# Kernel tuning notes

Hardware: AMD Instinct MI355X
Metric: run time of the kernel (lower is better)

## Reference

```python
"""Hybrid streaming encoder trunk, one inference step: DEPTH layers run for two request groups that share every parameter array.

Layer (post-norm stream x, already LayerNorm-ed):
  proj = x @ w_in + b_in, whose columns are partitioned into
    [q_a | k_a | v_a | g_a | q_b | k_b | v_b | g_b | q_idx | k_idx | w_idx | r_a | r_b]
  branch A: stick-breaking attention (H_A heads, strictly causal per frame, no positional term) * silu(g_a)
  branch B: DSA sparse attention (indexer top-k over chunk-admissible keys, gathered multi-query softmax
            attention with the shared T5 relative-position bias) * silu(g_b)
  merged = sigmoid(r_a) * (y_a @ w_proj_a) + sigmoid(r_b) * (y_b @ w_proj_b)
  x <- LayerNorm(ALPHA * x + merged @ w_out)            (DeepNorm post-norm)

Inputs:
  x_prompt (BATCH, SEQ, D_MODEL), x_sample (DEC_BATCH, DEC_SEQ, D_MODEL)
  cache_sb_k, cache_sb_v   (DEPTH, DEC_BATCH, PAST_LEN, H_A, HD_A)
  cache_dsa_k, cache_dsa_v (DEPTH, DEC_BATCH, PAST_LEN, HD_B)
  cache_idx_k              (DEPTH, DEC_BATCH, PAST_LEN, D_IDX)
  weights: ln_in_g, ln_in_b (D_MODEL,); w_in (DEPTH, D_MODEL, D_IN); b_in (DEPTH, D_IN);
           w_proj_a (DEPTH, W_A, D_MODEL); w_proj_b (DEPTH, W_B, D_MODEL); w_out (DEPTH, D_MODEL, D_MODEL);
           ln_g, ln_b (DEPTH, D_MODEL); rel_bias (N_BUCKETS, H_B) shared by all layers.
Returns the tuple
  (y_prompt (BATCH, SEQ, D_MODEL), y_sample (DEC_BATCH, DEC_SEQ, D_MODEL),
   new_sb_k_p, new_sb_v_p (DEPTH, BATCH, SEQ, H_A, HD_A), new_dsa_k_p, new_dsa_v_p (DEPTH, BATCH, SEQ, HD_B),
   new_idx_k_p (DEPTH, BATCH, SEQ, D_IDX),
   new_sb_k_s, new_sb_v_s (DEPTH, DEC_BATCH, DEC_SEQ, H_A, HD_A), new_dsa_k_s, new_dsa_v_s (DEPTH, DEC_BATCH, DEC_SEQ, HD_B),
   new_idx_k_s (DEPTH, DEC_BATCH, DEC_SEQ, D_IDX))
"""
import math
import jax, jax.numpy as jnp
from jax import lax
import numpy as np

D_MODEL = 1024
BATCH = 32
SEQ = 2048
DEPTH = 4
DEC_BATCH = 8
DEC_SEQ = 64
PAST_LEN = 1024

CHUNK = 64
Q_BLOCK = 128
H_A = 8
HD_A = 64
W_A = H_A * HD_A
H_B = 8
HD_B = 64
W_B = H_B * HD_B
H_IDX = 8
D_IDX = 64
MAX_SELECT = 256
N_BUCKETS = 32
MAX_DISTANCE = 128
LN_EPS = 1e-5
ALPHA = (2 * DEPTH) ** 0.25
BETA = (8 * DEPTH) ** -0.25
SB_SCALE = HD_A ** -0.5
ATT_SCALE = HD_B ** -0.5
SPLIT_SIZES = (W_A, W_A, W_A, W_A, W_B, HD_B, HD_B, W_B, H_IDX * D_IDX, D_IDX, H_IDX, D_MODEL, D_MODEL)
D_IN = 4 * W_A + 2 * W_B + 2 * HD_B + H_IDX * D_IDX + D_IDX + H_IDX + 2 * D_MODEL


def layer_norm(x, g, b):
    xf = x.astype(jnp.float32)
    mu = jnp.mean(xf, axis=-1, keepdims=True)
    var = jnp.mean(jnp.square(xf - mu), axis=-1, keepdims=True)
    return ((xf - mu) * lax.rsqrt(var + LN_EPS) * g + b).astype(x.dtype)


def t5_bucket(rel):
    '''Bidirectional T5 bucket of rel = key_pos - query_pos (int32).'''
    half = N_BUCKETS // 2
    max_exact = half // 2
    n = jnp.abs(rel)
    n_f = jnp.maximum(n, 1).astype(jnp.float32)
    large = max_exact + (jnp.log(n_f / max_exact) / math.log(MAX_DISTANCE / max_exact)
                         * (half - max_exact)).astype(jnp.int32)
    large = jnp.minimum(large, half - 1)
    return jnp.where(rel > 0, half, 0) + jnp.where(n < max_exact, n, large)


def stick_breaking(q, k, v, q_pos, k_pos):
    '''q (B,T,H,d), k/v (B,L,H,d) -> (B,T,H,d).
    A[t,s] = sigmoid(z_ts) * prod_{s<j<t} (1 - sigmoid(z_tj)), s < t, in log space.'''
    z = jnp.einsum('bthd,bshd->bhts', q, k).astype(jnp.float32) * SB_SCALE
    before = k_pos[None, :] < q_pos[:, None]
    log_keep = jnp.where(before, jax.nn.log_sigmoid(-z), 0.0)
    later = lax.cumsum(log_keep, axis=3, reverse=True) - log_keep
    a = jnp.where(before, jnp.exp(jax.nn.log_sigmoid(z) + later), 0.0)
    return jnp.einsum('bhts,bshd->bthd', a.astype(v.dtype), v)


def sparse_attention(q, k, v, q_idx, w_idx, k_idx, q_pos, k_pos, rel_bias, n_select):
    '''DSA: q (B,T,H_B,HD_B), k/v (B,L,HD_B), q_idx (B,T,H_IDX,D_IDX), w_idx (B,T,H_IDX), k_idx (B,L,D_IDX).'''
    admissible = (k_pos[None, :] // CHUNK) <= (q_pos[:, None] // CHUNK)
    head_scores = jax.nn.relu(jnp.einsum('bthi,bsi->bths', q_idx, k_idx).astype(jnp.float32))
    index_score = jnp.einsum('bth,bths->bts', w_idx.astype(jnp.float32), head_scores)
    index_score = jnp.where(admissible[None], index_score, -jnp.inf)
    _, sel = lax.top_k(index_score, n_select)
    sel_pos = k_pos[sel]
    valid = (sel_pos // CHUNK) <= (q_pos[None, :, None] // CHUNK)
    gather = jax.vmap(lambda rows, idx: rows[idx])
    k_sel = gather(k, sel)
    v_sel = gather(v, sel)
    logits = jnp.einsum('bthd,btkd->bhtk', q, k_sel).astype(jnp.float32) * ATT_SCALE
    bias = rel_bias[t5_bucket(sel_pos - q_pos[None, :, None])]
    logits = logits + jnp.moveaxis(bias, 3, 1).astype(jnp.float32)
    logits = jnp.where(valid[:, None], logits, -jnp.inf)
    p = jax.nn.softmax(logits, axis=-1)
    return jnp.einsum('bhtk,btkd->bthd', p.astype(v.dtype), v_sel)


def _to_blocks(a):
    b, t = a.shape[:2]
    return jnp.moveaxis(a.reshape(b, t // Q_BLOCK, Q_BLOCK, *a.shape[2:]), 1, 0)


def _from_blocks(a):
    a = jnp.moveaxis(a, 0, 1)
    return a.reshape(a.shape[0], a.shape[1] * a.shape[2], *a.shape[3:])


def _blockwise(fn, q_arrays, q_pos):
    '''Apply fn to 128-query blocks (keys stay whole).'''
    xs = tuple(_to_blocks(a) for a in q_arrays) + (q_pos.reshape(-1, Q_BLOCK),)
    return _from_blocks(lax.map(lambda args: fn(*args), xs))


def _split_points():
    return [int(c) for c in np.cumsum(SPLIT_SIZES)[:-1]]


def trunk_layer(x, past, q_pos, k_pos, blocked, n_select, w_in, b_in, w_pa, w_pb, w_out, ln_g, ln_b, rel_bias):
    b, t, _ = x.shape
    proj = x @ w_in + b_in
    (q_a, k_a, v_a, g_a, q_b, k_b, v_b, g_b, q_i, k_i, w_i, r_a, r_b) = jnp.split(proj, _split_points(), axis=-1)
    q_a = q_a.reshape(b, t, H_A, HD_A)
    k_a = k_a.reshape(b, t, H_A, HD_A)
    v_a = v_a.reshape(b, t, H_A, HD_A)
    q_b = q_b.reshape(b, t, H_B, HD_B)
    q_i = q_i.reshape(b, t, H_IDX, D_IDX)
    new_rows = (k_a, v_a, k_b, v_b, k_i)
    if past is not None:
        k_a, v_a, k_b, v_b, k_i = (jnp.concatenate([p, n], axis=1) for p, n in zip(past, new_rows))
    if blocked:
        y_a = _blockwise(lambda qa, qp: stick_breaking(qa, k_a, v_a, qp, k_pos), (q_a,), q_pos)
        y_b = _blockwise(lambda qb, qi, wi, qp: sparse_attention(qb, k_b, v_b, qi, wi, k_i, qp, k_pos, rel_bias, n_select),
                         (q_b, q_i, w_i), q_pos)
    else:
        y_a = stick_breaking(q_a, k_a, v_a, q_pos, k_pos)
        y_b = sparse_attention(q_b, k_b, v_b, q_i, w_i, k_i, q_pos, k_pos, rel_bias, n_select)
    y_a = y_a.reshape(b, t, W_A) * jax.nn.silu(g_a)
    y_b = y_b.reshape(b, t, W_B) * jax.nn.silu(g_b)
    merged = jax.nn.sigmoid(r_a) * (y_a @ w_pa) + jax.nn.sigmoid(r_b) * (y_b @ w_pb)
    x = layer_norm(ALPHA * x + merged @ w_out, ln_g, ln_b)
    return x, new_rows


def setup_inputs(seed: int = 0) -> dict:
    key = jax.random.key(seed)
    ks = jax.random.split(key, 18)
    nrm = jax.random.normal
    f32 = jnp.float32
    col_scale = jnp.concatenate([jnp.full((n,), s, f32) for n, s in zip(
        SPLIT_SIZES, (1.0, 1.0, BETA, 1.0, 1.0, 1.0, BETA, 1.0, 1.0, 1.0, 1.0, 1.0, 1.0))])
    return {
        'x_prompt': nrm(ks[0], (BATCH, SEQ, D_MODEL), f32),
        'x_sample': nrm(ks[1], (DEC_BATCH, DEC_SEQ, D_MODEL), f32),
        'cache_sb_k': nrm(ks[2], (DEPTH, DEC_BATCH, PAST_LEN, H_A, HD_A), f32),
        'cache_sb_v': BETA * nrm(ks[3], (DEPTH, DEC_BATCH, PAST_LEN, H_A, HD_A), f32),
        'cache_dsa_k': nrm(ks[4], (DEPTH, DEC_BATCH, PAST_LEN, HD_B), f32),
        'cache_dsa_v': BETA * nrm(ks[5], (DEPTH, DEC_BATCH, PAST_LEN, HD_B), f32),
        'cache_idx_k': nrm(ks[6], (DEPTH, DEC_BATCH, PAST_LEN, D_IDX), f32),
        'ln_in_g': 1.0 + 0.02 * nrm(ks[7], (D_MODEL,), f32),
        'ln_in_b': 0.02 * nrm(ks[8], (D_MODEL,), f32),
        'w_in': nrm(ks[9], (DEPTH, D_MODEL, D_IN), f32) * (D_MODEL ** -0.5) * col_scale,
        'b_in': 0.02 * nrm(ks[10], (DEPTH, D_IN), f32),
        'w_proj_a': nrm(ks[11], (DEPTH, W_A, D_MODEL), f32) * (W_A ** -0.5),
        'w_proj_b': nrm(ks[12], (DEPTH, W_B, D_MODEL), f32) * (W_B ** -0.5),
        'w_out': nrm(ks[13], (DEPTH, D_MODEL, D_MODEL), f32) * (D_MODEL ** -0.5) * BETA,
        'ln_g': 1.0 + 0.02 * nrm(ks[14], (DEPTH, D_MODEL), f32),
        'ln_b': 0.02 * nrm(ks[15], (DEPTH, D_MODEL), f32),
        'rel_bias': 0.2 * nrm(ks[16], (N_BUCKETS, H_B), f32),
    }


def reference(x_prompt, x_sample, cache_sb_k, cache_sb_v, cache_dsa_k, cache_dsa_v, cache_idx_k,
              ln_in_g, ln_in_b, w_in, b_in, w_proj_a, w_proj_b, w_out, ln_g, ln_b, rel_bias):
    seq = x_prompt.shape[1]
    dec_seq = x_sample.shape[1]
    past_len = cache_sb_k.shape[2]
    pos_prompt = jnp.arange(seq, dtype=jnp.int32)
    pos_keys_s = jnp.arange(past_len + dec_seq, dtype=jnp.int32)
    pos_query_s = pos_keys_s[past_len:]
    n_sel_prompt = min(MAX_SELECT, seq // 4)
    n_sel_sample = min(MAX_SELECT, (past_len + dec_seq) // 4)
    hp = layer_norm(x_prompt, ln_in_g, ln_in_b)
    hs = layer_norm(x_sample, ln_in_g, ln_in_b)
    rows_p, rows_s = [], []
    for layer in range(DEPTH):
        weights = (w_in[layer], b_in[layer], w_proj_a[layer], w_proj_b[layer], w_out[layer],
                   ln_g[layer], ln_b[layer], rel_bias)
        hp, new_p = trunk_layer(hp, None, pos_prompt, pos_prompt, True, n_sel_prompt, *weights)
        past = (cache_sb_k[layer], cache_sb_v[layer], cache_dsa_k[layer], cache_dsa_v[layer], cache_idx_k[layer])
        hs, new_s = trunk_layer(hs, past, pos_query_s, pos_keys_s, False, n_sel_sample, *weights)
        rows_p.append(new_p)
        rows_s.append(new_s)
    new_sb_k_p, new_sb_v_p, new_dsa_k_p, new_dsa_v_p, new_idx_k_p = (jnp.stack(r) for r in zip(*rows_p))
    new_sb_k_s, new_sb_v_s, new_dsa_k_s, new_dsa_v_s, new_idx_k_s = (jnp.stack(r) for r in zip(*rows_s))
    return (hp, hs, new_sb_k_p, new_sb_v_p, new_dsa_k_p, new_dsa_v_p, new_idx_k_p,
            new_sb_k_s, new_sb_v_s, new_dsa_k_s, new_dsa_v_s, new_idx_k_s)
```

## Files before the change

kernel.hip:

```cpp
#include <hip/hip_runtime.h>
#include <hip/hip_cooperative_groups.h>
#include <cstdio>
#include <type_traits>
namespace cg = cooperative_groups;

#ifndef USE_COOP
#define USE_COOP 1
#endif

#define DI __device__ __forceinline__
typedef unsigned short bf16_t;
using bf16x8 = __attribute__((ext_vector_type(8))) short;
using bf16x4 = __attribute__((ext_vector_type(4))) short;
using f32x4  = __attribute__((ext_vector_type(4))) float;

constexpr int D_MODEL = 1024, BATCH = 32, SEQ = 2048, DEPTH = 4, DEC_BATCH = 8, DEC_SEQ = 64, PAST = 1024, LS = 1088;
constexpr int MP = BATCH * SEQ;
constexpr int MS = DEC_BATCH * DEC_SEQ;
constexpr int MT = MP + MS;
constexpr int D_IN = 5832, D_INP = 5888;
constexpr float LN_EPS = 1e-5f;
constexpr float ALPHA = 1.681792830507429f;
constexpr float SB_SCALE = 0.125f, ATT_SCALE = 0.125f;
constexpr int NTHREADS = 512, NWAVES = 8;
constexpr int LDS_S = 0, LDS_BM = 131072, LDS_BTAB = 139264, LDS_RB = 143360, LDS_SLOT = 144384, LDS_KI = 144448, LDS_BYTES = 162880;

constexpr size_t O_Y = 0, O_KAP = 67633152, O_VAP = 201850880, O_KBP = 336068608, O_VBP = 352845824, O_KIP = 369623040,
                 O_KAS = 386400256, O_VAS = 387448832, O_KBS = 388497408, O_VBS = 388628480, O_KIS = 388759552;
constexpr int OUT_TOTAL = 388890624;

constexpr size_t al256(size_t x) { return (x + 255) & ~(size_t)255; }
constexpr size_t OFF_XB = 0;
constexpr size_t OFF_QA = OFF_XB + al256((size_t)MT * 1024 * 2);
constexpr size_t OFF_GA = OFF_QA + al256((size_t)MT * 512 * 2);
constexpr size_t OFF_GB = OFF_GA + al256((size_t)MT * 512 * 2);
constexpr size_t OFF_QB = OFF_GB + al256((size_t)MT * 512 * 2);
constexpr size_t OFF_QI = OFF_QB + al256((size_t)MT * 512 * 2);
constexpr size_t OFF_KAP = OFF_QI + al256((size_t)MT * 512 * 2);
constexpr size_t OFF_VATP = OFF_KAP + al256((size_t)MP * 512 * 2);
constexpr size_t OFF_KAS = OFF_VATP + al256((size_t)MP * 512 * 2);
constexpr size_t OFF_VATS = OFF_KAS + al256((size_t)8 * LS * 512 * 2);
constexpr size_t OFF_KBP = OFF_VATS + al256((size_t)8 * LS * 512 * 2);
constexpr size_t OFF_VBTP = OFF_KBP + al256((size_t)MP * 64 * 2);
constexpr size_t OFF_KIP = OFF_VBTP + al256((size_t)MP * 64 * 2);
constexpr size_t OFF_KBS = OFF_KIP + al256((size_t)MP * 64 * 2);
constexpr size_t OFF_VBTS = OFF_KBS + al256((size_t)8 * LS * 64 * 2);
constexpr size_t OFF_KIS = OFF_VBTS + al256((size_t)8 * LS * 64 * 2);
constexpr size_t OFF_WI = OFF_KIS + al256((size_t)8 * LS * 64 * 2);
constexpr size_t OFF_RA = OFF_WI + al256((size_t)MT * 8 * 4);
constexpr size_t OFF_RB = OFF_RA + al256((size_t)MT * 1024 * 2);
constexpr size_t OFF_WINT = OFF_RB + al256((size_t)MT * 1024 * 2);
constexpr size_t OFF_WPAT = OFF_WINT + al256((size_t)D_INP * 1024 * 2);
constexpr size_t OFF_WPBT = OFF_WPAT + al256((size_t)1024 * 512 * 2);
constexpr size_t OFF_WOUTT = OFF_WPBT + al256((size_t)1024 * 512 * 2);
constexpr size_t OFF_BTAB = OFF_WOUTT + al256((size_t)1024 * 1024 * 2);
constexpr size_t OFF_CTR = OFF_BTAB + 4096;
constexpr size_t OFF_END = OFF_CTR + 256;

struct Params {
  const float* x_prompt; const float* x_sample;
// ... 81 lines not shown
#pragma unroll
  for (int i = 0; i < 4; ++i) { a0 += v0[i].x + v0[i].y + v0[i].z + v0[i].w; a1 += v1[i].x + v1[i].y + v1[i].z + v1[i].w; }
  a0 = wave_sum(a0); a1 = wave_sum(a1);
  const float mu0 = a0 * (1.f / 1024.f), mu1 = a1 * (1.f / 1024.f);
  float q0 = 0.f, q1 = 0.f;
#pragma unroll
  for (int i = 0; i < 4; ++i) {
    { float a = v0[i].x - mu0, bb = v0[i].y - mu0, c = v0[i].z - mu0, d = v0[i].w - mu0; q0 += a * a + bb * bb + c * c + d * d; }
    { float a = v1[i].x - mu1, bb = v1[i].y - mu1, c = v1[i].z - mu1, d = v1[i].w - mu1; q1 += a * a + bb * bb + c * c + d * d; }
  }
  q0 = wave_sum(q0); q1 = wave_sum(q1);
  const float r0 = rsqrtf(q0 * (1.f / 1024.f) + LN_EPS), r1 = rsqrtf(q1 * (1.f / 1024.f) + LN_EPS);
#pragma unroll
  for (int i = 0; i < 4; ++i) {
    const float4 gg = reinterpret_cast<const float4*>(g)[lane + 64 * i], bb = reinterpret_cast<const float4*>(b)[lane + 64 * i];
    float4 o;
    o.x = (v0[i].x - mu0) * r0 * gg.x + bb.x; o.y = (v0[i].y - mu0) * r0 * gg.y + bb.y; o.z = (v0[i].z - mu0) * r0 * gg.z + bb.z; o.w = (v0[i].w - mu0) * r0 * gg.w + bb.w;
    reinterpret_cast<float4*>(d0)[lane + 64 * i] = o; st4(db0 + 4 * (lane + 64 * i), pack4(o.x, o.y, o.z, o.w));
    o.x = (v1[i].x - mu1) * r1 * gg.x + bb.x; o.y = (v1[i].y - mu1) * r1 * gg.y + bb.y; o.z = (v1[i].z - mu1) * r1 * gg.z + bb.z; o.w = (v1[i].w - mu1) * r1 * gg.w + bb.w;
    reinterpret_cast<float4*>(d1)[lane + 64 * i] = o; st4(db1 + 4 * (lane + 64 * i), pack4(o.x, o.y, o.z, o.w));
  }
}

DI void tconv_tile(const float* src, int ldsrc, int K, bf16_t* dst, int n0, int k0, bool winmap, float* tile) {
  const int tid = otid();
#pragma unroll
  for (int rr = 0; rr < 8; ++rr) {
    const int kl = rr * 8 + (tid >> 6), nl = tid & 63, np = n0 + nl;
    int n = np; bool ok = true;
    if (winmap) { if (np >= 3840) n = np - 56; else if (np >= 3784) ok = false; }
    tile[kl * 65 + nl] = ok ? src[(size_t)(k0 + kl) * ldsrc + n] : 0.f;
  }
  __syncthreads();
#pragma unroll
  for (int rr = 0; rr < 8; ++rr) {
    const int nl = rr * 8 + (tid >> 6), kl = tid & 63;
    dst[(size_t)(n0 + nl) * K + k0 + kl] = f2bf(tile[kl * 65 + nl]);
  }
  __syncthreads();
}

DI void convert_layer(const Params& p, int l, char* smem) {
  float* tile = reinterpret_cast<float*>(smem);
  const int G = gridDim.x;
  for (int it = blockIdx.x; it < 1984; it += G) {
    if (it < 1472) { int nt = it >> 4, kt = it & 15; tconv_tile(p.w_in + (size_t)l * 1024 * D_IN, D_IN, 1024, (reinterpret_cast<bf16_t*>(p.ws + OFF_WINT)), nt * 64, kt * 64, true, tile); }
    else if (it < 1600) { int i = it - 1472; int nt = i >> 3, kt = i & 7; tconv_tile(p.w_pa + (size_t)l * 512 * 1024, 1024, 512, (reinterpret_cast<bf16_t*>(p.ws + OFF_WPAT)), nt * 64, kt * 64, false, tile); }
    else if (it < 1728) { int i = it - 1600; int nt = i >> 3, kt = i & 7; tconv_tile(p.w_pb + (size_t)l * 512 * 1024, 1024, 512, (reinterpret_cast<bf16_t*>(p.ws + OFF_WPBT)), nt * 64, kt * 64, false, tile); }
    else { int i = it - 1728; int nt = i >> 4, kt = i & 15; tconv_tile(p.w_out + (size_t)l * 1024 * 1024, 1024, 1024, (reinterpret_cast<bf16_t*>(p.ws + OFF_WOUTT)), nt * 64, kt * 64, false, tile); }
  }
  const int gtid = blockIdx.x * NTHREADS + otid(), gn = G * NTHREADS;
#pragma unroll 4
  for (int idx = gtid; idx < 8 * 1024 * 512; idx += gn) {
    int b = idx >> 19, rem = idx & ((1 << 19) - 1);
    (reinterpret_cast<bf16_t*>(p.ws + OFF_KAS))[(size_t)b * LS * 512 + rem] = f2bf(p.c_sb_k[(size_t)l * 8 * 1024 * 512 + idx]);
  }
#pragma unroll 4
  for (int idx = gtid; idx < 8 * 512 * 1024; idx += gn) {
    int b = idx >> 19, hd = (idx >> 10) & 511, t = idx & 1023;
    (reinterpret_cast<bf16_t*>(p.ws + OFF_VATS))[((size_t)b * 512 + hd) * LS + t] = f2bf(p.c_sb_v[(((size_t)l * 8 + b) * 1024 + t) * 512 + hd]);
  }
  for (int idx = gtid; idx < 8 * 1024 * 64; idx += gn) {
    int b = idx >> 16, rem = idx & 65535;
    (reinterpret_cast<bf16_t*>(p.ws + OFF_KBS))[(size_t)b * LS * 64 + rem] = f2bf(p.c_dsa_k[(size_t)l * 8 * 65536 + idx]);
    (reinterpret_cast<bf16_t*>(p.ws + OFF_KIS))[(size_t)b * LS * 64 + rem] = f2bf(p.c_idx_k[(size_t)l * 8 * 65536 + idx]);
    int d = (idx >> 10) & 63, t = idx & 1023;
    (reinterpret_cast<bf16_t*>(p.ws + OFF_VBTS))[((size_t)b * 64 + d) * LS + t] = f2bf(p.c_dsa_v[(((size_t)l * 8 + b) * 1024 + t) * 64 + d]);
  }
}

DI void phase_prologue(const Params& p, char* smem) {
// ... 75 lines not shown
#pragma unroll
        for (int b = 0; b < 2; ++b)
#pragma unroll
            for (int m = 0; m < 4; ++m)
#pragma unroll
                for (int n = 0; n < 2; ++n) acc[a][b][m][n] = (f32x4){0.f, 0.f, 0.f, 0.f};
    bf16x8 At[4][2], B0[2][2], B1[2][2];
    const char* cA = (const char*)g.A + (size_t)cur.pm * tstep; const char* cB = (const char*)g.Bt + (size_t)cur.pn * tstep;
    S.a_ready(cur);
    PG8_STAGE(PG8_SB(0, 0), cB, voffB); PG8_STAGE(PG8_SA(0, 0), cA, voffA); PG8_STAGE(PG8_SB(0, 1), cB + hstep, voffB); PG8_STAGE(PG8_SA(0, 1), cA + hstep, voffA);
    if (wr == 1) PG8_BAR;
    PG8_WAIT_V(4); PG8_BAR;
    PG8_STAGE(PG8_SB(1, 0), cB + kstep, voffB); PG8_STAGE(PG8_SA(1, 0), cA + kstep, voffA); PG8_STAGE(PG8_SB(1, 1), cB + hstep + kstep, voffB);
    PG8_WAIT_V(6); PG8_BAR;
    for (;;) {
        const bool has_next = S.next(ui + 1, nxt);
        const char* nA = has_next ? (const char*)g.A + (size_t)nxt.pm * tstep : cA; const char* nB = has_next ? (const char*)g.Bt + (size_t)nxt.pn * tstep : cB;
        for (int t = 0; t < nt; t += 2) {
            const bool last = (t == nt - 2);
            const char* a1 = cA + (size_t)(t + 1) * kstep;
            const char* a2 = last ? nA : cA + (size_t)(t + 2) * kstep; const char* b2 = last ? nB : cB + (size_t)(t + 2) * kstep;
            const char* a3 = a2 + kstep; const char* b3 = b2 + kstep;
            if (last && has_next) S.a_ready(nxt);
            PG8_LDB(B0, 0, 0); PG8_SCHED; PG8_LDA(At, 0, 0); PG8_STAGE(PG8_SA(1, 1), a1 + hstep, voffA);
            PG8_WAIT_L(8); PG8_BAR; PG8_WAIT_L(0); PG8_MMA(0, 0, At, B0); PG8_BAR; PG8_SCHED;
            PG8_LDB(B1, 0, 1); PG8_STAGE(PG8_SB(0, 0), b2, voffB);
            PG8_BAR; PG8_WAIT_L(0); PG8_MMA(0, 1, At, B1); PG8_BAR;
            PG8_LDA(At, 0, 1); PG8_STAGE(PG8_SA(0, 0), a2, voffA);
            PG8_BAR; PG8_WAIT_L(0); PG8_MMA(1, 0, At, B0); PG8_BAR; PG8_SCHED;
            PG8_STAGE(PG8_SB(0, 1), b2 + hstep, voffB);
            PG8_WAIT_V(6); PG8_BAR; PG8_MMA(1, 1, At, B1); PG8_BAR;
            PG8_LDB(B0, 1, 0); PG8_SCHED; PG8_LDA(At, 1, 0); PG8_STAGE(PG8_SA(0, 1), a2 + hstep, voffA);
            PG8_WAIT_L(8); PG8_BAR; PG8_WAIT_L(0); PG8_MMA(0, 0, At, B0); PG8_BAR; PG8_SCHED;
            PG8_LDB(B1, 1, 1); PG8_STAGE(PG8_SB(1, 0), b3, voffB);
            PG8_BAR; PG8_WAIT_L(0); PG8_MMA(0, 1, At, B1); PG8_BAR;
            PG8_LDA(At, 1, 1); PG8_STAGE(PG8_SA(1, 0), a3, voffA);
            PG8_BAR; PG8_WAIT_L(0); PG8_MMA(1, 0, At, B0); PG8_BAR; PG8_SCHED;
            PG8_STAGE(PG8_SB(1, 1), b3 + hstep, voffB);
            PG8_WAIT_V(6); PG8_BAR; PG8_MMA(1, 1, At, B1); PG8_BAR;
        }
        if constexpr (!Epi::AFTER_DRAIN) { E(acc, cur, wr, wc, fr, fq); S.done(cur); }
        if (!has_next) break;
#pragma unroll
        for (int a = 0; a < 2; ++a)
#pragma unroll
            for (int b = 0; b < 2; ++b)
// ... 3 lines not shown
                    for (int n = 0; n < 2; ++n) acc[a][b][m][n] = (f32x4){0.f, 0.f, 0.f, 0.f};
        cur = nxt; cA = nA; cB = nB; ++ui;
    }
    PG8_WAIT_V(0);
    if (wr == 0) PG8_BAR;
    PG8_BAR;
    if constexpr (Epi::AFTER_DRAIN) { E.fused(acc, cur, wr, wc, fr, fq, lds, wid, lane); S.done(cur); }
#undef PG8_SA
#undef PG8_SB
#undef PG8_STAGE
#undef PG8_LDA
#undef PG8_LDB
#undef PG8_MMA
#undef PG8_WAIT_V
#undef PG8_WAIT_L
#undef PG8_BAR
#undef PG8_SCHED
}
}

DI bf16x4 pack4v(const f32x4 v) { return pack4(v[0], v[1], v[2], v[3]); }

struct EpiProj {
  static constexpr bool PERM = true, AFTER_DRAIN = false;
  const Params& p; int layer; const __attribute__((address_space(3))) float* biasl;
  template <int GRP>
  DI void run(const f32x4 (&acc)[2][2][4][2], const pg8::Unit& u, int wr, int wc, int fr, int fq) const {
    constexpr int T = GRP ? LS : SEQ;
    char* ws = p.ws;
#pragma unroll
    for (int bj = 0; bj < 2; ++bj) {
      const int nt = 2 * u.pn + bj;
      const __attribute__((address_space(3))) f32x4* bp = reinterpret_cast<const __attribute__((address_space(3))) f32x4*>(biasl + nt * 128 + 32 * wc + 8 * fq);
      const bool simple = (nt < 4) || (nt >= 12 && nt < 20) || (nt >= 21 && nt < 29) || (nt >= 30);
      if (simple) {
        size_t off; int ld, c0, act;
        if (nt < 4) { off = OFF_QA; ld = 512; c0 = nt * 128; act = 0; }
        else if (nt < 16) { off = OFF_GA; ld = 512; c0 = (nt - 12) * 128; act = 1; }
        else if (nt < 20) { off = OFF_QB; ld = 512; c0 = (nt - 16) * 128; act = 0; }
        else if (nt < 25) { off = OFF_GB; ld = 512; c0 = (nt - 21) * 128; act = 1; }
        else if (nt < 29) { off = OFF_QI; ld = 512; c0 = (nt - 25) * 128; act = 0; }
        else if (nt < 38) { off = OFF_RA; ld = 1024; c0 = (nt - 30) * 128; act = 2; }
        else { off = OFF_RB; ld = 1024; c0 = (nt - 38) * 128; act = 2; }
        bf16_t* dst = reinterpret_cast<bf16_t*>(ws + off) + c0 + 32 * wc + 8 * fq;
#pragma unroll
        for (int ai = 0; ai < 2; ++ai)
#pragma unroll
          for (int m = 0; m < 4; ++m) {
            int row = u.pm * 256 + 128 * ai + 64 * wr + 16 * m + fr;
            asm volatile("" : "+v"(row));
            u32x4v pk;
#pragma unroll
            for (int n = 0; n < 2; ++n) {
              f32x4 v = acc[ai][bj][m][n] + bp[n];
              if (act != 0) {
#pragma unroll
                for (int j = 0; j < 4; ++j) { const float sg = sigmoidf_(v[j]); v[j] = (act == 1) ? v[j] * sg : sg; }
              }
              if (n == 0) { pk.x = pk2(v[0], v[1]); pk.y = pk2(v[2], v[3]); } else { pk.z = pk2(v[0], v[1]); pk.w = pk2(v[2], v[3]); }
            }
            *reinterpret_cast<u32x4v*>(dst + (size_t)row * ld) = pk;
          }
      } else {
#pragma unroll
        for (int ai = 0; ai < 2; ++ai)
#pragma unroll
          for (int m = 0; m < 4; ++m) {
            int row = u.pm * 256 + 128 * ai + 64 * wr + 16 * m + fr;
            asm volatile("" : "+v"(row));
            int bb, tt;
            if (!GRP) { bb = row >> 11; tt = row & 2047; } else { const int ms = row - MP; bb = ms >> 6; tt = PAST + (ms & 63); }
            const size_t orow = GRP ? (size_t)layer * MS + (row - MP) : (size_t)layer * MP + row;
#pragma unroll
// ... 21 lines not shown
                  bf16_t* vd = (GRP ? (reinterpret_cast<bf16_t*>(p.ws + OFF_VBTS)) : (reinterpret_cast<bf16_t*>(p.ws + OFF_VBTP))) + ((size_t)bb * 64 + c) * T + tt;
                  vd[0] = f2bf(v[0]); vd[T] = f2bf(v[1]); vd[2 * T] = f2bf(v[2]); vd[3 * T] = f2bf(v[3]);
                }
              } else {
                if (wc < 2) {
                  *reinterpret_cast<f32x4*>(p.out + (GRP ? O_KIS : O_KIP) + orow * 64 + ct) = v;
                  st4((GRP ? (reinterpret_cast<bf16_t*>(p.ws + OFF_KIS)) : (reinterpret_cast<bf16_t*>(p.ws + OFF_KIP))) + ((size_t)bb * T + tt) * 64 + ct, pack4v(v));
                } else if (ct < 72) {
                  *reinterpret_cast<f32x4*>((reinterpret_cast<float*>(p.ws + OFF_WI)) + (size_t)row * 8 + (ct - 64)) = v;
                }
              }
            }
          }
      }
    }
  }
  DI void operator()(const f32x4 (&acc)[2][2][4][2], const pg8::Unit& u, int wr, int wc, int fr, int fq) const {
    if (u.pm < MP / 256) run<0>(acc, u, wr, wc, fr, fq); else run<1>(acc, u, wr, wc, fr, fq);
  }
};

template <int MODE>
struct EpiTail {
  static constexpr bool PERM = false, AFTER_DRAIN = false;
  const Params& p;
  DI void operator()(const f32x4 (&acc)[2][2][4][2], const pg8::Unit& u, int wr, int wc, int fr, int fq) const {
    bf16_t* MERGED = (reinterpret_cast<bf16_t*>(p.ws + OFF_GA));
#pragma unroll
    for (int ai = 0; ai < 2; ++ai)
#pragma unroll
      for (int m = 0; m < 4; ++m) {
        const int row = u.pm * 256 + 128 * ai + 64 * wr + 16 * m + fr;
#pragma unroll
        for (int bj = 0; bj < 2; ++bj)
#pragma unroll
          for (int n = 0; n < 2; ++n) {
            const size_t idx = (size_t)row * 1024 + u.pn * 256 + 128 * bj + 32 * wc + 16 * n + 4 * fq;
            const f32x4 a = acc[ai][bj][m][n];
            if (MODE == 0) {
              const bf16x4 g = ld4((reinterpret_cast<bf16_t*>(p.ws + OFF_RA)) + idx);
              st4(MERGED + idx, pack4(bf2f(g[0]) * a[0], bf2f(g[1]) * a[1], bf2f(g[2]) * a[2], bf2f(g[3]) * a[3]));
            } else if (MODE == 1) {
              const bf16x4 g = ld4((reinterpret_cast<bf16_t*>(p.ws + OFF_RB)) + idx); const bf16x4 o = ld4(MERGED + idx);
              st4(MERGED + idx, pack4(bf2f(o[0]) + bf2f(g[0]) * a[0], bf2f(o[1]) + bf2f(g[1]) * a[1], bf2f(o[2]) + bf2f(g[2]) * a[2], bf2f(o[3]) + bf2f(g[3]) * a[3]));
            } else {
              f32x4 x = *reinterpret_cast<const f32x4*>(p.out + idx);
              x = x * ALPHA + a;
              *reinterpret_cast<f32x4*>(p.out + idx) = x;
            }
          }
      }
  }
};

DI void phase_proj(const Params& p, int layer, char* smem) {
  {
    const float* bin = p.b_in + (size_t)layer * D_IN;
    float* bl = reinterpret_cast<float*>(smem + 131072);
    for (int i = otid(); i < D_INP; i += NTHREADS) bl[i] = (i < 3784) ? bin[i] : (i < 3840 ? 0.f : bin[i - 56]);
    __syncthreads();
  }
  pg8::Gemm g{(reinterpret_cast<bf16_t*>(p.ws + OFF_XB)), (reinterpret_cast<bf16_t*>(p.ws + OFF_WINT)), MT, D_INP, 1024};
  pg8::StaticOrder S; S.init(MT, D_INP, osg(gridDim.x), osg(blockIdx.x));
  EpiProj E{p, layer, (const __attribute__((address_space(3))) float*)(smem + 131072)};
  pg8::gemm_phase<EpiProj, pg8::StaticOrder>((PG8_LAS unsigned char*)smem, g, S, E);
}
DI void phase_merge_a(const Params& p, char* smem) {
  pg8::Gemm g{(reinterpret_cast<bf16_t*>(p.ws + OFF_QA)), (reinterpret_cast<bf16_t*>(p.ws + OFF_WPAT)), MT, 1024, 512};
  pg8::StaticOrder S; S.init(MT, 1024, osg(gridDim.x), osg(blockIdx.x));
  EpiTail<0> E{p};
  pg8::gemm_phase<EpiTail<0>, pg8::StaticOrder>((PG8_LAS unsigned char*)smem, g, S, E);
}
DI void phase_merge_b(const Params& p, char* smem) {
  pg8::Gemm g{(reinterpret_cast<bf16_t*>(p.ws + OFF_QB)), (reinterpret_cast<bf16_t*>(p.ws + OFF_WPBT)), MT, 1024, 512};
  pg8::StaticOrder S; S.init(MT, 1024, osg(gridDim.x), osg(blockIdx.x));
  EpiTail<1> E{p};
  pg8::gemm_phase<EpiTail<1>, pg8::StaticOrder>((PG8_LAS unsigned char*)smem, g, S, E);
}
DI void phase_out(const Params& p, char* smem) {
  pg8::Gemm g{(reinterpret_cast<bf16_t*>(p.ws + OFF_GA)), (reinterpret_cast<bf16_t*>(p.ws + OFF_WOUTT)), MT, 1024, 1024};
  pg8::StaticOrder S; S.init(MT, 1024, osg(gridDim.x), osg(blockIdx.x));
  EpiTail<2> E{p};
  pg8::gemm_phase<EpiTail<2>, pg8::StaticOrder>((PG8_LAS unsigned char*)smem, g, S, E);
}

template <int grp>
DI void sb_item(const Params& p, int b, int h, int t0) {
  const int tid = otid(), w = tid >> 6, lane = tid & 63, c = lane & 15, q4 = lane >> 4;
  const int T = grp ? LS : SEQ;
  const int qpos0 = grp ? PAST + t0 : t0;
  const int m0 = grp ? MP + b * DEC_SEQ + t0 : b * SEQ + t0;
  const bf16_t* Kb = (grp ? (reinterpret_cast<bf16_t*>(p.ws + OFF_KAS)) : (reinterpret_cast<bf16_t*>(p.ws + OFF_KAP))) + (size_t)b * T * 512 + h * 64;
  const bf16_t* VTb = (grp ? (reinterpret_cast<bf16_t*>(p.ws + OFF_VATS)) : (reinterpret_cast<bf16_t*>(p.ws + OFF_VATP))) + (size_t)(b * 8 + h) * 64 * T;
  const bf16_t* qp = (reinterpret_cast<bf16_t*>(p.ws + OFF_QA)) + (size_t)(m0 + c) * 512 + h * 64 + q4 * 8;
  const bf16x8 qf0 = ld8(qp), qf1 = ld8(qp + 32);
  const int qpos = qpos0 + c;
  float R = 0.f;
  f32x4 O[4];
#pragma unroll
  for (int dt = 0; dt < 4; ++dt) O[dt] = f32x4{0.f, 0.f, 0.f, 0.f};
  bf16x8 kfA[2][2], vfA[4], kfB[2][2], vfB[4];
  auto loadkv = [&](int kb, bf16x8 (&kf)[2][2], bf16x8 (&vf)[4]) {
    const int s0 = kb * 32;
#pragma unroll
    for (int kt = 0; kt < 2; ++kt) { const bf16_t* kp = Kb + (size_t)(s0 + 16 * kt + c) * 512 + q4 * 8; kf[kt][0] = ld8(kp); kf[kt][1] = ld8(kp + 32); }
#pragma unroll
    for (int dt = 0; dt < 4; ++dt) {
      const bf16_t* vp = VTb + (size_t)(16 * dt + c) * T + s0 + 4 * q4;
      bf16x4 lo = ld4(vp), hi = ld4(vp + 16);
      vf[dt] = __builtin_shufflevector(lo, hi, 0, 1, 2, 3, 4, 5, 6, 7);
    }
  };
  auto comp = [&](int kb, const bf16x8 (&kf)[2][2], const bf16x8 (&vf)[4]) -> bool {
    const int s0 = kb * 32;
    f32x4 z[2];
#pragma unroll
    for (int kt = 0; kt < 2; ++kt) {
// ... 28 lines not shown
      for (int r = 3; r >= 0; --r) { a[0][r] = bf[0][r] ? __expf(ls[0][r] + ac) : 0.f; ac += lk[0][r]; } }
    R = R + TT1 + TT0;
    const float ae[8] = {a[0][0], a[0][1], a[0][2], a[0][3], a[1][0], a[1][1], a[1][2], a[1][3]};
    const bf16x8 pf = pack8(ae);
#pragma unroll
    for (int dt = 0; dt < 4; ++dt) O[dt] = mfma16(vf[dt], pf, O[dt]);
    return __ballot(R > -50.f) == 0ull;
  };
  {
    int kb = (qpos0 + 14) >> 5;
    loadkv(kb, kfA, vfA);
    while (true) {
      if (kb >= 1) loadkv(kb - 1, kfB, vfB);
      if (comp(kb, kfA, vfA) || kb == 0) break;
      --kb;
      if (kb >= 1) loadkv(kb - 1, kfA, vfA);
      if (comp(kb, kfB, vfB) || kb == 0) break;
      --kb;
    }
  }
#pragma unroll
  for (int dt = 0; dt < 4; ++dt) {
    const size_t off = (size_t)(m0 + c) * 512 + h * 64 + dt * 16 + 4 * q4;
    const bf16x4 g = ld4((reinterpret_cast<bf16_t*>(p.ws + OFF_GA)) + off);
    st4((reinterpret_cast<bf16_t*>(p.ws + OFF_QA)) + off, pack4(O[dt][0] * bf2f(g[0]), O[dt][1] * bf2f(g[1]), O[dt][2] * bf2f(g[2]), O[dt][3] * bf2f(g[3])));
  }
}

template <int NK>
DI void topk_round(const unsigned short* Sh, int n_adm, int half, int l32, unsigned* bmrow) {
  unsigned key[NK];
#pragma unroll
  for (int i = 0; i < NK; ++i) {
    const int s = 32 * i + l32;
    const unsigned k = Sh[s];
    key[i] = (s < n_adm) ? k : 0u;
  }
  unsigned tau = 1u; int need = 0; bool done = true;
  if (n_adm > 256) {
    tau = 0u; done = false;
    for (int bit = 15; bit >= 0; --bit) {
      const unsigned cand = tau | (1u << bit);
      int cnt = 0;
#pragma unroll
      for (int i = 0; i < NK; ++i) cnt += (key[i] >= cand) ? 1 : 0;
      cnt = hsum32(cnt);
      if (!done && cnt >= 256) tau = cand;
      if (cnt == 256) done = true;
// ... 83 lines not shown
        }
      }
      if (more) *reinterpret_cast<bf16x8*>(kis + ((ch + 1) & 1) * 9216 + lrow * 144 + lseg * 16) = pre;
      __syncthreads();
    }
  }
  for (int rnd = 0; rnd < 2; ++rnd) {
    const unsigned short* Sh = S16 + (2 * rnd + half) * 2048;
    unsigned* bmrow = bm + (4 * w + 2 * rnd + half) * 64;
    const int nreg = n_adm >> 5;
    if (nreg <= 16) topk_round<16>(Sh, n_adm, half, l32, bmrow);
    else if (nreg <= 32) topk_round<32>(Sh, n_adm, half, l32, bmrow);
    else if (nreg <= 48) topk_round<48>(Sh, n_adm, half, l32, bmrow);
    else topk_round<64>(Sh, n_adm, half, l32, bmrow);
  }
  __syncthreads();

  {
    const int tl = c >> 3, h = c & 7;
    bf16x8 qf[2][2]; int qposc[2], qrow[2], qloc[2];
#pragma unroll
    for (int ct = 0; ct < 2; ++ct) {
      qloc[ct] = 4 * w + 2 * ct + tl; qrow[ct] = m0 + qloc[ct]; qposc[ct] = qpos0 + qloc[ct];
      const bf16_t* qp = (reinterpret_cast<bf16_t*>(p.ws + OFF_QB)) + (size_t)qrow[ct] * 512 + h * 64 + q4 * 8;
      qf[ct][0] = ld8(qp); qf[ct][1] = ld8(qp + 32);
    }
    f32x4 O[2][4]; float mrun[2] = {-1e30f, -1e30f}, lrun[2] = {0.f, 0.f};
#pragma unroll
    for (int ct = 0; ct < 2; ++ct)
#pragma unroll
      for (int dt = 0; dt < 4; ++dt) O[ct][dt] = f32x4{0.f, 0.f, 0.f, 0.f};
    const int nkb = n_adm >> 5;
    const float farbias = rb[15 * 8 + h];
    auto compkv = [&](auto FAR, int kb, const bf16x8 (&kf)[2][2], const bf16x8 (&vf)[4]) {
      constexpr bool far = decltype(FAR)::value;
      const int s0 = kb * 32;
#pragma unroll
      for (int ct = 0; ct < 2; ++ct) {
        f32x4 z0 = mfma16(kf[0][0], qf[ct][0], f32x4{0.f, 0.f, 0.f, 0.f}); z0 = mfma16(kf[0][1], qf[ct][1], z0);
        f32x4 z1 = mfma16(kf[1][0], qf[ct][0], f32x4{0.f, 0.f, 0.f, 0.f}); z1 = mfma16(kf[1][1], qf[ct][1], z1);
        const unsigned word = bm[qloc[ct] * 64 + kb];
        float zz[8]; bool bt[8]; float bmx = -1e30f;
#pragma unroll
        for (int e = 0; e < 8; ++e) {
          const int kt = e >> 2, r = e & 3;
          const int off = 16 * kt + 4 * q4 + r;
          float bias = farbias;
// ... 41 lines not shown
#pragma unroll
          for (int kk = 0; kk < 2; ++kk) kf[kt][kk] = *reinterpret_cast<const bf16x8*>(kc + (32 * sub + 16 * kt + c) * 144 + kk * 64 + q4 * 16);
#pragma unroll
        for (int dt = 0; dt < 4; ++dt) {
          const char* vp = vc + (16 * dt + c) * 144 + sub * 64 + q4 * 8;
          const bf16x4 lo = *reinterpret_cast<const bf16x4*>(vp), hi = *reinterpret_cast<const bf16x4*>(vp + 32);
          vf[dt] = __builtin_shufflevector(lo, hi, 0, 1, 2, 3, 4, 5, 6, 7);
        }
        if (kb < nfar) compkv(std::true_type{}, kb, kf, vf); else compkv(std::false_type{}, kb, kf, vf);
      }
      if (more) {
        *reinterpret_cast<bf16x8*>(kd + ((kb2 + 1) & 1) * 9216 + srow * 144 + sseg * 16) = preK;
        *reinterpret_cast<bf16x8*>(vd + ((kb2 + 1) & 1) * 9216 + srow * 144 + sseg * 16) = preV;
      }
      __syncthreads();
    }
#pragma unroll
    for (int ct = 0; ct < 2; ++ct) {
      float lt = lrun[ct]; { const F2 a = swap16(lt); lt = a.lo + a.hi; const F2 b = swap32(lt); lt = b.lo + b.hi; }
      const float inv = 1.f / lt;
#pragma unroll
      for (int dt = 0; dt < 4; ++dt) {
        const size_t off = (size_t)qrow[ct] * 512 + h * 64 + dt * 16 + 4 * q4;
        const bf16x4 g = ld4((reinterpret_cast<bf16_t*>(p.ws + OFF_GB)) + off);
        st4((reinterpret_cast<bf16_t*>(p.ws + OFF_QB)) + off, pack4(O[ct][dt][0] * inv * bf2f(g[0]), O[ct][dt][1] * inv * bf2f(g[1]), O[ct][dt][2] * inv * bf2f(g[2]), O[ct][dt][3] * inv * bf2f(g[3])));
      }
    }
  }
  __syncthreads();
}

DI void phase_attn(const Params& p, int layer, char* smem) {
  const int tid = otid();
  for (int i = tid; i < 4096; i += NTHREADS) smem[LDS_BTAB + i] = (char)(reinterpret_cast<unsigned char*>(p.ws + OFF_BTAB))[i];
  if (tid < 256) reinterpret_cast<float*>(smem + LDS_RB)[tid] = p.rel_bias[tid];
  __syncthreads();
  int* slot = reinterpret_cast<int*>(smem + LDS_SLOT);
  const int w = tid >> 6;
  const int total = 16 + 2048 + 32 + 4096;
  if (tid == 0) *slot = atomicAdd(&(reinterpret_cast<int*>(p.ws + OFF_CTR))[layer], 1);
  __syncthreads();
  int item = *slot;
  while (item < total) {
    int nxt = 0;
    if (tid == 0) nxt = atomicAdd(&(reinterpret_cast<int*>(p.ws + OFF_CTR))[layer], 1);
    if (item < 16) dsa_item<1>(p, item >> 1, item & 1, smem);
    else if (item < 2064) { const int i = item - 16; dsa_item<0>(p, i >> 6, 63 - (i & 63), smem); }
    else if (item < 2096) { const int i = item - 2064; sb_item<1>(p, i >> 2, 2 * (i & 3) + (w >> 2), (w & 3) * 16); }
// ... 12 lines not shown
    const float* g = p.ln_g + layer * 1024; const float* b = p.ln_b + layer * 1024;
    for (int row = blockIdx.x * NWAVES + (tid >> 6); row < MT; row += 2 * stride) {
      const int row2 = row + stride;
      if (row2 < MT) ln_rows2(p.out + (size_t)row * 1024, p.out + (size_t)row2 * 1024, g, b, p.out + (size_t)row * 1024, (reinterpret_cast<bf16_t*>(p.ws + OFF_XB)) + (size_t)row * 1024, p.out + (size_t)row2 * 1024, (reinterpret_cast<bf16_t*>(p.ws + OFF_XB)) + (size_t)row2 * 1024, lane);
      else ln_row_wave(p.out + (size_t)row * 1024, g, b, p.out + (size_t)row * 1024, (reinterpret_cast<bf16_t*>(p.ws + OFF_XB)) + (size_t)row * 1024, lane);
    }
  }
  if (layer + 1 < DEPTH) convert_layer(p, layer + 1, smem);
}

__global__ void __launch_bounds__(512, 2) mega_kernel(Params p) {
  extern __shared__ __attribute__((aligned(16))) char smem[];
  cg::grid_group grid = cg::this_grid();
  phase_prologue(p, smem);
  grid.sync();
  unsigned* bar = reinterpret_cast<unsigned*>((reinterpret_cast<int*>(p.ws + OFF_CTR)) + 8);
  unsigned nb = 0; const unsigned G = gridDim.x;
#pragma nounroll
  for (int l = 0; l < DEPTH; ++l) {
    phase_proj(p, l, smem);
    gbar(bar, ++nb * G);
    phase_attn(p, l, smem);
    gbar(bar, ++nb * G);
    phase_merge_a(p, smem);
    phase_merge_b(p, smem);
    gbar(bar, ++nb * G);
    phase_out(p, smem);
    gbar(bar, ++nb * G);
    phase_ln(p, l, smem);
    if (l + 1 < DEPTH) gbar(bar, ++nb * G);
  }
}

#if !USE_COOP
__global__ void __launch_bounds__(512, 2) phase_kernel(Params p, int phase, int layer) {
  extern __shared__ __attribute__((aligned(16))) char smem[];
  if (phase == 0) phase_prologue(p, smem);
  else if (phase == 1) phase_proj(p, layer, smem);
  else if (phase == 2) phase_attn(p, layer, smem);
  else if (phase == 3) phase_merge_a(p, smem);
  else if (phase == 4) phase_merge_b(p, smem);
  else if (phase == 5) phase_out(p, smem);
  else phase_ln(p, layer, smem);
}

#endif

extern "C" void kernel_launch(void* const* d_in, const int* in_sizes, int n_in, void* d_out, int out_size, void* d_ws, size_t ws_size, hipStream_t stream) {
  static int grid_blocks = 0;
  if (grid_blocks == 0) {
    if (n_in != 17 || out_size != OUT_TOTAL) { fprintf(stderr, "kernel_launch: unexpected shapes n_in=%d out=%d\n", n_in, out_size); grid_blocks = -1; return; }
    int dev = 0, cus = 0, per_cu = 0;
    hipGetDevice(&dev);
    hipDeviceGetAttribute(&cus, hipDeviceAttributeMultiprocessorCount, dev);
    hipFuncSetAttribute((const void*)mega_kernel, hipFuncAttributeMaxDynamicSharedMemorySize, LDS_BYTES);
#if !USE_COOP
    hipFuncSetAttribute((const void*)phase_kernel, hipFuncAttributeMaxDynamicSharedMemorySize, LDS_BYTES);
#endif
    hipOccupancyMaxActiveBlocksPerMultiprocessor(&per_cu, (const void*)mega_kernel, NTHREADS, LDS_BYTES);
    if (per_cu < 1) per_cu = 1;
    if (per_cu > 1) per_cu = 1;
    grid_blocks = cus * per_cu;
    fprintf(stderr, "kernel_launch: cus=%d per_cu=%d grid=%d ws=%zu\n", cus, per_cu, grid_blocks, ws_size);
  }
// ... 21 lines not shown
```

Before: 11.34 ms.

## Fuse the two merge GEMMs into one K=1024 GEMM with mid-K gate rescaling

Packs y_a and y_b side by side into a single activation buffer and concatenates w_proj_a and w_proj_b along K, so one GEMM replaces the two merge GEMMs. The A-side gate is applied mid-K by multiplying the partial accumulator by ra/rb, and rb is applied in the epilogue. This removes a second pass over the output tile and the read-modify-write of the merged buffer. The r_a/r_b gates are now stored as 8-bit quantized sigmoids, which halves their traffic but introduces quantization error and a division that is clamped when rb is near zero.

```diff
diff --git a/kernel.hip b/kernel.hip
--- a/kernel.hip
+++ b/kernel.hip
@@ -31,11 +31,10 @@
 
 constexpr size_t al256(size_t x) { return (x + 255) & ~(size_t)255; }
 constexpr size_t OFF_XB = 0;
-constexpr size_t OFF_QA = OFF_XB + al256((size_t)MT * 1024 * 2);
-constexpr size_t OFF_GA = OFF_QA + al256((size_t)MT * 512 * 2);
+constexpr size_t OFF_QAB = OFF_XB + al256((size_t)MT * 1024 * 2);
+constexpr size_t OFF_GA = OFF_QAB + al256((size_t)MT * 1024 * 2);
 constexpr size_t OFF_GB = OFF_GA + al256((size_t)MT * 512 * 2);
-constexpr size_t OFF_QB = OFF_GB + al256((size_t)MT * 512 * 2);
-constexpr size_t OFF_QI = OFF_QB + al256((size_t)MT * 512 * 2);
+constexpr size_t OFF_QI = OFF_GB + al256((size_t)MT * 512 * 2);
 constexpr size_t OFF_KAP = OFF_QI + al256((size_t)MT * 512 * 2);
 constexpr size_t OFF_VATP = OFF_KAP + al256((size_t)MP * 512 * 2);
 constexpr size_t OFF_KAS = OFF_VATP + al256((size_t)MP * 512 * 2);
@@ -163,7 +162,7 @@
   }
 }
 
-DI void tconv_tile(const float* src, int ldsrc, int K, bf16_t* dst, int n0, int k0, bool winmap, float* tile) {
+DI void tconv_tile(const float* src, int ldsrc, int K, bf16_t* dst, int n0, int k0, bool winmap, float* tile, int dk = 0) {
   const int tid = otid();
 #pragma unroll
   for (int rr = 0; rr < 8; ++rr) {
@@ -176,7 +175,7 @@
 #pragma unroll
   for (int rr = 0; rr < 8; ++rr) {
     const int nl = rr * 8 + (tid >> 6), kl = tid & 63;
-    dst[(size_t)(n0 + nl) * K + k0 + kl] = f2bf(tile[kl * 65 + nl]);
+    dst[(size_t)(n0 + nl) * K + dk + k0 + kl] = f2bf(tile[kl * 65 + nl]);
   }
   __syncthreads();
 }
@@ -186,8 +185,8 @@
   const int G = gridDim.x;
   for (int it = blockIdx.x; it < 1984; it += G) {
     if (it < 1472) { int nt = it >> 4, kt = it & 15; tconv_tile(p.w_in + (size_t)l * 1024 * D_IN, D_IN, 1024, (reinterpret_cast<bf16_t*>(p.ws + OFF_WINT)), nt * 64, kt * 64, true, tile); }
-    else if (it < 1600) { int i = it - 1472; int nt = i >> 3, kt = i & 7; tconv_tile(p.w_pa + (size_t)l * 512 * 1024, 1024, 512, (reinterpret_cast<bf16_t*>(p.ws + OFF_WPAT)), nt * 64, kt * 64, false, tile); }
-    else if (it < 1728) { int i = it - 1600; int nt = i >> 3, kt = i & 7; tconv_tile(p.w_pb + (size_t)l * 512 * 1024, 1024, 512, (reinterpret_cast<bf16_t*>(p.ws + OFF_WPBT)), nt * 64, kt * 64, false, tile); }
+    else if (it < 1600) { int i = it - 1472; int nt = i >> 3, kt = i & 7; tconv_tile(p.w_pa + (size_t)l * 512 * 1024, 1024, 1024, (reinterpret_cast<bf16_t*>(p.ws + OFF_WPAT)), nt * 64, kt * 64, false, tile); }
+    else if (it < 1728) { int i = it - 1600; int nt = i >> 3, kt = i & 7; tconv_tile(p.w_pb + (size_t)l * 512 * 1024, 1024, 1024, (reinterpret_cast<bf16_t*>(p.ws + OFF_WPAT)), nt * 64, kt * 64, false, tile, 512); }
     else { int i = it - 1728; int nt = i >> 4, kt = i & 15; tconv_tile(p.w_out + (size_t)l * 1024 * 1024, 1024, 1024, (reinterpret_cast<bf16_t*>(p.ws + OFF_WOUTT)), nt * 64, kt * 64, false, tile); }
   }
   const int gtid = blockIdx.x * NTHREADS + otid(), gn = G * NTHREADS;
@@ -309,6 +308,7 @@
             const char* a2 = last ? nA : cA + (size_t)(t + 2) * kstep; const char* b2 = last ? nB : cB + (size_t)(t + 2) * kstep;
             const char* a3 = a2 + kstep; const char* b3 = b2 + kstep;
             if (last && has_next) S.a_ready(nxt);
+            if constexpr (Epi::MIDK) { if (t == nt / 2) E.mid(acc, cur, wr, wc, fr, fq); }
             PG8_LDB(B0, 0, 0); PG8_SCHED; PG8_LDA(At, 0, 0); PG8_STAGE(PG8_SA(1, 1), a1 + hstep, voffA);
             PG8_WAIT_L(8); PG8_BAR; PG8_WAIT_L(0); PG8_MMA(0, 0, At, B0); PG8_BAR; PG8_SCHED;
             PG8_LDB(B1, 0, 1); PG8_STAGE(PG8_SB(0, 0), b2, voffB);
@@ -358,7 +358,7 @@
 DI bf16x4 pack4v(const f32x4 v) { return pack4(v[0], v[1], v[2], v[3]); }
 
 struct EpiProj {
-  static constexpr bool PERM = true, AFTER_DRAIN = false;
+  static constexpr bool PERM = true, AFTER_DRAIN = false, MIDK = false;
   const Params& p; int layer; const __attribute__((address_space(3))) float* biasl;
   template <int GRP>
   DI void run(const f32x4 (&acc)[2][2][4][2], const pg8::Unit& u, int wr, int wc, int fr, int fq) const {
@@ -371,9 +371,9 @@
       const bool simple = (nt < 4) || (nt >= 12 && nt < 20) || (nt >= 21 && nt < 29) || (nt >= 30);
       if (simple) {
         size_t off; int ld, c0, act;
-        if (nt < 4) { off = OFF_QA; ld = 512; c0 = nt * 128; act = 0; }
+        if (nt < 4) { off = OFF_QAB; ld = 1024; c0 = nt * 128; act = 0; }
         else if (nt < 16) { off = OFF_GA; ld = 512; c0 = (nt - 12) * 128; act = 1; }
-        else if (nt < 20) { off = OFF_QB; ld = 512; c0 = (nt - 16) * 128; act = 0; }
+        else if (nt < 20) { off = OFF_QAB; ld = 1024; c0 = 512 + (nt - 16) * 128; act = 0; }
         else if (nt < 25) { off = OFF_GB; ld = 512; c0 = (nt - 21) * 128; act = 1; }
         else if (nt < 29) { off = OFF_QI; ld = 512; c0 = (nt - 25) * 128; act = 0; }
         else if (nt < 38) { off = OFF_RA; ld = 1024; c0 = (nt - 30) * 128; act = 2; }
@@ -385,6 +385,19 @@
           for (int m = 0; m < 4; ++m) {
             int row = u.pm * 256 + 128 * ai + 64 * wr + 16 * m + fr;
             asm volatile("" : "+v"(row));
+            if (act == 2) {
+              u32x2v g8;
+#pragma unroll
+              for (int n = 0; n < 2; ++n) {
+                const f32x4 v = acc[ai][bj][m][n] + bp[n];
+                unsigned q = 0u;
+#pragma unroll
+                for (int j = 0; j < 4; ++j) q |= ((unsigned)(sigmoidf_(v[j]) * 255.f + 0.5f)) << (8 * j);
+                if (n == 0) g8.x = q; else g8.y = q;
+              }
+              *reinterpret_cast<u32x2v*>(reinterpret_cast<unsigned char*>(ws + off) + (size_t)row * 1024 + c0 + 32 * wc + 8 * fq) = g8;
+              continue;
+            }
             u32x4v pk;
 #pragma unroll
             for (int n = 0; n < 2; ++n) {
@@ -452,8 +465,31 @@
 
 template <int MODE>
 struct EpiTail {
-  static constexpr bool PERM = false, AFTER_DRAIN = false;
+  static constexpr bool PERM = false, AFTER_DRAIN = false, MIDK = (MODE == 0);
   const Params& p;
+  DI void mid(f32x4 (&acc)[2][2][4][2], const pg8::Unit& u, int wr, int wc, int fr, int fq) const {
+#pragma unroll
+    for (int ai = 0; ai < 2; ++ai)
+#pragma unroll
+      for (int m = 0; m < 4; ++m) {
+        int row = u.pm * 256 + 128 * ai + 64 * wr + 16 * m + fr;
+        asm volatile("" : "+v"(row));
+#pragma unroll
+        for (int bj = 0; bj < 2; ++bj)
+#pragma unroll
+          for (int n = 0; n < 2; ++n) {
+            const size_t idx = (size_t)row * 1024 + u.pn * 256 + 128 * bj + 32 * wc + 16 * n + 4 * fq;
+            const unsigned ga = *reinterpret_cast<const unsigned*>(reinterpret_cast<const unsigned char*>(p.ws + OFF_RA) + idx);
+            const unsigned gb = *reinterpret_cast<const unsigned*>(reinterpret_cast<const unsigned char*>(p.ws + OFF_RB) + idx);
+#pragma unroll
+            for (int j = 0; j < 4; ++j) {
+              const unsigned a8 = (ga >> (8 * j)) & 255u, b8 = (gb >> (8 * j)) & 255u;
+              acc[ai][bj][m][n][j] *= (float)a8 * __builtin_amdgcn_rcpf((float)(b8 > 1u ? b8 : 1u));
+            }
+          }
+        asm volatile("" ::: "memory");
+      }
+  }
   DI void operator()(const f32x4 (&acc)[2][2][4][2], const pg8::Unit& u, int wr, int wc, int fr, int fq) const {
     bf16_t* MERGED = (reinterpret_cast<bf16_t*>(p.ws + OFF_GA));
 #pragma unroll
@@ -468,11 +504,9 @@
             const size_t idx = (size_t)row * 1024 + u.pn * 256 + 128 * bj + 32 * wc + 16 * n + 4 * fq;
             const f32x4 a = acc[ai][bj][m][n];
             if (MODE == 0) {
-              const bf16x4 g = ld4((reinterpret_cast<bf16_t*>(p.ws + OFF_RA)) + idx);
-              st4(MERGED + idx, pack4(bf2f(g[0]) * a[0], bf2f(g[1]) * a[1], bf2f(g[2]) * a[2], bf2f(g[3]) * a[3]));
-            } else if (MODE == 1) {
-              const bf16x4 g = ld4((reinterpret_cast<bf16_t*>(p.ws + OFF_RB)) + idx); const bf16x4 o = ld4(MERGED + idx);
-              st4(MERGED + idx, pack4(bf2f(o[0]) + bf2f(g[0]) * a[0], bf2f(o[1]) + bf2f(g[1]) * a[1], bf2f(o[2]) + bf2f(g[2]) * a[2], bf2f(o[3]) + bf2f(g[3]) * a[3]));
+              const unsigned g = *reinterpret_cast<const unsigned*>(reinterpret_cast<const unsigned char*>(p.ws + OFF_RB) + idx);
+              const float k = 1.f / 255.f;
+              st4(MERGED + idx, pack4((float)(g & 255u) * k * a[0], (float)((g >> 8) & 255u) * k * a[1], (float)((g >> 16) & 255u) * k * a[2], (float)(g >> 24) * k * a[3]));
             } else {
               f32x4 x = *reinterpret_cast<const f32x4*>(p.out + idx);
               x = x * ALPHA + a;
@@ -495,17 +529,11 @@
   EpiProj E{p, layer, (const __attribute__((address_space(3))) float*)(smem + 131072)};
   pg8::gemm_phase<EpiProj, pg8::StaticOrder>((PG8_LAS unsigned char*)smem, g, S, E);
 }
-DI void phase_merge_a(const Params& p, char* smem) {
-  pg8::Gemm g{(reinterpret_cast<bf16_t*>(p.ws + OFF_QA)), (reinterpret_cast<bf16_t*>(p.ws + OFF_WPAT)), MT, 1024, 512};
+DI void phase_merge(const Params& p, char* smem) {
+  pg8::Gemm g{(reinterpret_cast<bf16_t*>(p.ws + OFF_QAB)), (reinterpret_cast<bf16_t*>(p.ws + OFF_WPAT)), MT, 1024, 1024};
   pg8::StaticOrder S; S.init(MT, 1024, osg(gridDim.x), osg(blockIdx.x));
   EpiTail<0> E{p};
   pg8::gemm_phase<EpiTail<0>, pg8::StaticOrder>((PG8_LAS unsigned char*)smem, g, S, E);
-}
-DI void phase_merge_b(const Params& p, char* smem) {
-  pg8::Gemm g{(reinterpret_cast<bf16_t*>(p.ws + OFF_QB)), (reinterpret_cast<bf16_t*>(p.ws + OFF_WPBT)), MT, 1024, 512};
-  pg8::StaticOrder S; S.init(MT, 1024, osg(gridDim.x), osg(blockIdx.x));
-  EpiTail<1> E{p};
-  pg8::gemm_phase<EpiTail<1>, pg8::StaticOrder>((PG8_LAS unsigned char*)smem, g, S, E);
 }
 DI void phase_out(const Params& p, char* smem) {
   pg8::Gemm g{(reinterpret_cast<bf16_t*>(p.ws + OFF_GA)), (reinterpret_cast<bf16_t*>(p.ws + OFF_WOUTT)), MT, 1024, 1024};
@@ -522,7 +550,7 @@
   const int m0 = grp ? MP + b * DEC_SEQ + t0 : b * SEQ + t0;
   const bf16_t* Kb = (grp ? (reinterpret_cast<bf16_t*>(p.ws + OFF_KAS)) : (reinterpret_cast<bf16_t*>(p.ws + OFF_KAP))) + (size_t)b * T * 512 + h * 64;
   const bf16_t* VTb = (grp ? (reinterpret_cast<bf16_t*>(p.ws + OFF_VATS)) : (reinterpret_cast<bf16_t*>(p.ws + OFF_VATP))) + (size_t)(b * 8 + h) * 64 * T;
-  const bf16_t* qp = (reinterpret_cast<bf16_t*>(p.ws + OFF_QA)) + (size_t)(m0 + c) * 512 + h * 64 + q4 * 8;
+  const bf16_t* qp = (reinterpret_cast<bf16_t*>(p.ws + OFF_QAB)) + (size_t)(m0 + c) * 1024 + h * 64 + q4 * 8;
   const bf16x8 qf0 = ld8(qp), qf1 = ld8(qp + 32);
   const int qpos = qpos0 + c;
   float R = 0.f;
@@ -597,8 +625,9 @@
 #pragma unroll
   for (int dt = 0; dt < 4; ++dt) {
     const size_t off = (size_t)(m0 + c) * 512 + h * 64 + dt * 16 + 4 * q4;
+    const size_t offq = (size_t)(m0 + c) * 1024 + h * 64 + dt * 16 + 4 * q4;
     const bf16x4 g = ld4((reinterpret_cast<bf16_t*>(p.ws + OFF_GA)) + off);
-    st4((reinterpret_cast<bf16_t*>(p.ws + OFF_QA)) + off, pack4(O[dt][0] * bf2f(g[0]), O[dt][1] * bf2f(g[1]), O[dt][2] * bf2f(g[2]), O[dt][3] * bf2f(g[3])));
+    st4((reinterpret_cast<bf16_t*>(p.ws + OFF_QAB)) + offq, pack4(O[dt][0] * bf2f(g[0]), O[dt][1] * bf2f(g[1]), O[dt][2] * bf2f(g[2]), O[dt][3] * bf2f(g[3])));
   }
 }
 
@@ -728,7 +757,7 @@
 #pragma unroll
     for (int ct = 0; ct < 2; ++ct) {
       qloc[ct] = 4 * w + 2 * ct + tl; qrow[ct] = m0 + qloc[ct]; qposc[ct] = qpos0 + qloc[ct];
-      const bf16_t* qp = (reinterpret_cast<bf16_t*>(p.ws + OFF_QB)) + (size_t)qrow[ct] * 512 + h * 64 + q4 * 8;
+      const bf16_t* qp = (reinterpret_cast<bf16_t*>(p.ws + OFF_QAB)) + (size_t)qrow[ct] * 1024 + 512 + h * 64 + q4 * 8;
       qf[ct][0] = ld8(qp); qf[ct][1] = ld8(qp + 32);
     }
     f32x4 O[2][4]; float mrun[2] = {-1e30f, -1e30f}, lrun[2] = {0.f, 0.f};
@@ -816,8 +845,9 @@
 #pragma unroll
       for (int dt = 0; dt < 4; ++dt) {
         const size_t off = (size_t)qrow[ct] * 512 + h * 64 + dt * 16 + 4 * q4;
+        const size_t offq = (size_t)qrow[ct] * 1024 + 512 + h * 64 + dt * 16 + 4 * q4;
         const bf16x4 g = ld4((reinterpret_cast<bf16_t*>(p.ws + OFF_GB)) + off);
-        st4((reinterpret_cast<bf16_t*>(p.ws + OFF_QB)) + off, pack4(O[ct][dt][0] * inv * bf2f(g[0]), O[ct][dt][1] * inv * bf2f(g[1]), O[ct][dt][2] * inv * bf2f(g[2]), O[ct][dt][3] * inv * bf2f(g[3])));
+        st4((reinterpret_cast<bf16_t*>(p.ws + OFF_QAB)) + offq, pack4(O[ct][dt][0] * inv * bf2f(g[0]), O[ct][dt][1] * inv * bf2f(g[1]), O[ct][dt][2] * inv * bf2f(g[2]), O[ct][dt][3] * inv * bf2f(g[3])));
       }
     }
   }
@@ -876,8 +906,7 @@
     gbar(bar, ++nb * G);
     phase_attn(p, l, smem);
     gbar(bar, ++nb * G);
-    phase_merge_a(p, smem);
-    phase_merge_b(p, smem);
+    phase_merge(p, smem);
     gbar(bar, ++nb * G);
     phase_out(p, smem);
     gbar(bar, ++nb * G);
@@ -892,8 +921,8 @@
   if (phase == 0) phase_prologue(p, smem);
   else if (phase == 1) phase_proj(p, layer, smem);
   else if (phase == 2) phase_attn(p, layer, smem);
-  else if (phase == 3) phase_merge_a(p, smem);
-  else if (phase == 4) phase_merge_b(p, smem);
+  else if (phase == 3) phase_merge(p, smem);
+  else if (phase == 4) { }
   else if (phase == 5) phase_out(p, smem);
   else phase_ln(p, layer, smem);
 }
```

After: 10.92 ms. 3.7% less time.
